# Kernel tuning notes

Measured on AMD Instinct MI355X. Metric: run time of the kernel, lower is better.

Reference implementation:

```python
"""One inference step of a hybrid decoder trunk with parallel head groups (Hymba-style).

Each layer: adaLN(c)-modulated RMSNorm -> ONE combined input projection whose columns
are partitioned into [pool group u (POOL_WIDTH) | retention q | k | v | gate (RET_WIDTH each)].
Mixer A: causal multi-scale pooling over four channel groups (trailing windows 2,4,8,16,
cumulative-sum form, mean minus the token itself, per-group linear map, per-channel scale).
Mixer B: multi-scale retention (per-head decay gamma_h, rotary rotation of q/k,
chunkwise-recurrent form with per-token causal decay mask, per-head group norm, swish gate).
Both outputs are concatenated and sent through ONE output projection, gated residual add.
Then adaLN-modulated RMSNorm -> gated MLP whose gate branch passes a causal depthwise
conv (width 3) before SiLU -> gated residual add. Final RMSNorm.

Inputs:
  x_prompt (BATCH, SEQ, D_MODEL), x_sample (DEC_BATCH, DEC_SEQ, D_MODEL)
  c_prompt (BATCH, D_MODEL), c_sample (DEC_BATCH, D_MODEL)
  state_pool (DEPTH, DEC_BATCH, POOL_BUF, POOL_WIDTH)       last 15 pooling-input rows
  state_ret  (DEPTH, DEC_BATCH, RET_HEADS, RET_HEAD_DIM, RET_HEAD_DIM)  retention matrix state
  state_conv (DEPTH, DEC_BATCH, CONV_W-1, D_FF)             last 2 up-projected gate rows
  weights (leading DEPTH axis except g_final)
Output tuple:
  (y_prompt (BATCH, SEQ, D_MODEL),
   y_sample (DEC_BATCH, DEC_SEQ, D_MODEL),
   new_pool_prompt (DEPTH, BATCH, POOL_BUF, POOL_WIDTH),
   new_ret_prompt  (DEPTH, BATCH, RET_HEADS, RET_HEAD_DIM, RET_HEAD_DIM),
   new_conv_prompt (DEPTH, BATCH, CONV_W-1, D_FF),
   new_pool_sample (DEPTH, DEC_BATCH, POOL_BUF, POOL_WIDTH),
   new_ret_sample  (DEPTH, DEC_BATCH, RET_HEADS, RET_HEAD_DIM, RET_HEAD_DIM),
   new_conv_sample (DEPTH, DEC_BATCH, CONV_W-1, D_FF))
"""
import jax, jax.numpy as jnp
from jax import lax

D_MODEL = 1024
BATCH = 8
SEQ = 2048
DEPTH = 1
DEC_BATCH = 128
DEC_SEQ = 1
PAST_LEN = 16384

MIX_WIDTH = D_MODEL
POOL_WIDTH = MIX_WIDTH // 4
POOL_WINDOWS = (2, 4, 8, 16)
POOL_GROUPS = len(POOL_WINDOWS)
POOL_GROUP_DIM = POOL_WIDTH // POOL_GROUPS
POOL_BUF = max(POOL_WINDOWS) - 1
RET_WIDTH = MIX_WIDTH - POOL_WIDTH
RET_HEAD_DIM = 128
RET_HEADS = RET_WIDTH // RET_HEAD_DIM
RET_CHUNK = 128
ROPE_BASE = 10000.0
D_FF = ((8 * D_MODEL // 3 + 127) // 128) * 128
CONV_W = 3
N_MOD = 6
IN_COLS = POOL_WIDTH + 4 * RET_WIDTH
EPS = 1e-6
F32 = jnp.float32


def rmsnorm(x, g):
    xf = x.astype(F32)
    y = xf * lax.rsqrt(jnp.mean(xf * xf, axis=-1, keepdims=True) + EPS)
    return (y * g.astype(F32)).astype(x.dtype)


def rope(x, pos):
    half = x.shape[-1] // 2
    inv = ROPE_BASE ** (-jnp.arange(half, dtype=F32) / half)
    ang = pos.astype(F32)[:, None] * inv[None, :]
    cos, sin = jnp.cos(ang), jnp.sin(ang)
    x1, x2 = x[..., :half], x[..., half:]
    return jnp.concatenate([x1 * cos - x2 * sin, x1 * sin + x2 * cos], axis=-1)


def ret_log_gammas():
    return jnp.log(1.0 - jnp.exp2(-5.0 - jnp.arange(RET_HEADS, dtype=F32)))


def pool_mix(u_ext, pos0, w_pool, ls_pool):
    B = u_ext.shape[0]
    L = u_ext.shape[1] - POOL_BUF
    uf = u_ext.astype(F32)
    cs = jnp.concatenate([jnp.zeros_like(uf[:, :1]), jnp.cumsum(uf, axis=1)], axis=1)
    hi = POOL_BUF + 1 + jnp.arange(L)
    pos = pos0 + jnp.arange(L)
    u_new = uf[:, POOL_BUF:]
    outs = []
    for g, w in enumerate(POOL_WINDOWS):
        lo_c, hi_c = g * POOL_GROUP_DIM, (g + 1) * POOL_GROUP_DIM
        csg = cs[:, :, lo_c:hi_c]
        s = csg[:, hi] - csg[:, hi - w]
        cnt = jnp.minimum(w, pos + 1).astype(F32)
        outs.append(s / cnt[None, :, None] - u_new[:, :, lo_c:hi_c])
    p = jnp.stack(outs, axis=2)
    y = jnp.einsum('blgc,gcd->blgd', p, w_pool.astype(F32)).reshape(B, L, POOL_WIDTH)
    return y * ls_pool.astype(F32)


def retention(q, k, v, s0):
    B, H, L, d = q.shape
    C = RET_CHUNK if L % RET_CHUNK == 0 else L
    NC = L // C
    lg = ret_log_gammas()
    j = jnp.arange(C, dtype=F32)
    diff = j[:, None] - j[None, :]
    mask = jnp.where(diff >= 0, jnp.exp(lg[:, None, None] * jnp.maximum(diff, 0.0)), 0.0)
    q_dec = jnp.exp(lg[:, None] * (j + 1.0))[None, :, :, None]
    k_dec = jnp.exp(lg[:, None] * (C - 1.0 - j))[None, :, :, None]
    chunk_dec = jnp.exp(lg * C)[None, :, None, None]

    def step(s, qkv):
        qc, kc, vc = qkv
        att = jnp.einsum('bhid,bhjd->bhij', qc, kc) * mask
        o = (jnp.einsum('bhij,bhjd->bhid', att, vc)
             + jnp.einsum('bhik,bhkv->bhiv', qc, s) * q_dec)
        s_new = s * chunk_dec + jnp.einsum('bhjk,bhjv->bhkv', kc * k_dec, vc)
        return s_new, o

    split = lambda t: jnp.moveaxis(t.reshape(B, H, NC, C, d), 2, 0)
    s_fin, o = lax.scan(step, s0, (split(q), split(k), split(v)))
    o = jnp.moveaxis(o, 0, 2).reshape(B, H, L, d)
    return o, s_fin


def block(x, c, pool_prev, ret_prev, conv_prev, pos0,
          g_mix, g_ffn, w_ada, b_ada, w_in, w_pool, ls_pool, w_out,
          w_ffn_in, conv_w, conv_b, w_ffn_out):
    B, L, _ = x.shape
    mod = (jax.nn.silu(c.astype(F32)) @ w_ada + b_ada).reshape(B, N_MOD, 1, D_MODEL)
    sh_m, sc_m, gt_m, sh_f, sc_f, gt_f = (mod[:, i] for i in range(N_MOD))

    h = rmsnorm(x, g_mix) * (1.0 + sc_m) + sh_m
    z = h @ w_in
    P, R = POOL_WIDTH, RET_WIDTH
    u, q, k, v, gate = jnp.split(z, [P, P + R, P + 2 * R, P + 3 * R], axis=-1)

    u_ext = jnp.concatenate([pool_prev.astype(u.dtype), u], axis=1)
    pool_out = pool_mix(u_ext, pos0, w_pool, ls_pool)

    heads = lambda t: t.reshape(B, L, RET_HEADS, RET_HEAD_DIM).transpose(0, 2, 1, 3).astype(F32)
    pos = pos0 + jnp.arange(L)
    qh = rope(heads(q), pos)
    kh = rope(heads(k), pos) * (RET_HEAD_DIM ** -0.5)
    o, s_new = retention(qh, kh, heads(v), ret_prev.astype(F32))
    mu = jnp.mean(o, axis=-1, keepdims=True)
    var = jnp.mean(jnp.square(o - mu), axis=-1, keepdims=True)
    o = ((o - mu) * lax.rsqrt(var + EPS)).transpose(0, 2, 1, 3).reshape(B, L, RET_WIDTH)
    ret_out = jax.nn.silu(gate.astype(F32)) * o

    mix = jnp.concatenate([pool_out, ret_out], axis=-1) @ w_out
    x = x + gt_m * mix

    h = rmsnorm(x, g_ffn) * (1.0 + sc_f) + sh_f
    a, b = jnp.split(h @ w_ffn_in, [D_FF], axis=-1)
    a_ext = jnp.concatenate([conv_prev.astype(a.dtype), a], axis=1)
    acc = a_ext[:, 0:L] * conv_w[0]
    for i in range(1, CONV_W):
        acc = acc + a_ext[:, i:i + L] * conv_w[i]
    f = (jax.nn.silu(acc + conv_b) * b) @ w_ffn_out
    x = x + gt_f * f
    return x, u_ext[:, -POOL_BUF:], s_new, a_ext[:, -(CONV_W - 1):]


def setup_inputs(seed: int = 0) -> dict:
    key = jax.random.key(seed)
    ks = jax.random.split(key, 24)
    n = lambda k, s, scale: jax.random.normal(k, s, F32) * scale
    return {
        "x_prompt": n(ks[0], (BATCH, SEQ, D_MODEL), 1.0),
        "x_sample": n(ks[1], (DEC_BATCH, DEC_SEQ, D_MODEL), 1.0),
        "c_prompt": n(ks[2], (BATCH, D_MODEL), 1.0),
        "c_sample": n(ks[3], (DEC_BATCH, D_MODEL), 1.0),
        "state_pool": n(ks[4], (DEPTH, DEC_BATCH, POOL_BUF, POOL_WIDTH), 1.0),
        "state_ret": n(ks[5], (DEPTH, DEC_BATCH, RET_HEADS, RET_HEAD_DIM, RET_HEAD_DIM), 0.5),
        "state_conv": n(ks[6], (DEPTH, DEC_BATCH, CONV_W - 1, D_FF), 1.0),
        "g_mix": 1.0 + n(ks[7], (DEPTH, D_MODEL), 0.05),
        "g_ffn": 1.0 + n(ks[8], (DEPTH, D_MODEL), 0.05),
        "w_ada": n(ks[9], (DEPTH, D_MODEL, N_MOD * D_MODEL), 0.5 * D_MODEL ** -0.5),
        "b_ada": n(ks[10], (DEPTH, N_MOD * D_MODEL), 0.01),
        "w_in": n(ks[11], (DEPTH, D_MODEL, IN_COLS), D_MODEL ** -0.5),
        "w_pool": n(ks[12], (DEPTH, POOL_GROUPS, POOL_GROUP_DIM, POOL_GROUP_DIM), POOL_GROUP_DIM ** -0.5),
        "ls_pool": 1.0 + n(ks[13], (DEPTH, POOL_WIDTH), 0.1),
        "w_out": n(ks[14], (DEPTH, MIX_WIDTH, D_MODEL), MIX_WIDTH ** -0.5),
        "w_ffn_in": n(ks[15], (DEPTH, D_MODEL, 2 * D_FF), D_MODEL ** -0.5),
        "conv_w": n(ks[16], (DEPTH, CONV_W, D_FF), CONV_W ** -0.5),
        "conv_b": n(ks[17], (DEPTH, D_FF), 0.01),
        "w_ffn_out": n(ks[18], (DEPTH, D_FF, D_MODEL), D_FF ** -0.5),
        "g_final": 1.0 + n(ks[19], (D_MODEL,), 0.05),
    }


def reference(x_prompt, x_sample, c_prompt, c_sample, state_pool, state_ret, state_conv,
              g_mix, g_ffn, w_ada, b_ada, w_in, w_pool, ls_pool, w_out,
              w_ffn_in, conv_w, conv_b, w_ffn_out, g_final):
    yp, ys = x_prompt, x_sample
    bp = x_prompt.shape[0]
    pp_pool, pp_ret, pp_conv, sp_pool, sp_ret, sp_conv = [], [], [], [], [], []
    for l in range(DEPTH):
        params = (g_mix[l], g_ffn[l], w_ada[l], b_ada[l], w_in[l], w_pool[l], ls_pool[l],
                  w_out[l], w_ffn_in[l], conv_w[l], conv_b[l], w_ffn_out[l])
        yp, a1, a2, a3 = block(yp, c_prompt,
                               jnp.zeros((bp, POOL_BUF, POOL_WIDTH), x_prompt.dtype),
                               jnp.zeros((bp, RET_HEADS, RET_HEAD_DIM, RET_HEAD_DIM), F32),
                               jnp.zeros((bp, CONV_W - 1, D_FF), x_prompt.dtype),
                               0, *params)
        ys, b1, b2, b3 = block(ys, c_sample, state_pool[l], state_ret[l], state_conv[l],
                               PAST_LEN, *params)
        pp_pool.append(a1); pp_ret.append(a2); pp_conv.append(a3)
        sp_pool.append(b1); sp_ret.append(b2); sp_conv.append(b3)
    yp = rmsnorm(yp, g_final)
    ys = rmsnorm(ys, g_final)
    return (yp, ys, jnp.stack(pp_pool), jnp.stack(pp_ret), jnp.stack(pp_conv),
            jnp.stack(sp_pool), jnp.stack(sp_ret), jnp.stack(sp_conv))
```

## Files before the change

kernel.hip:

```cpp
#include <hip/hip_runtime.h>
#include <hip/hip_cooperative_groups.h>
#include <cstdio>
#include <cstdint>
namespace cg = cooperative_groups;

#ifndef MK_MULTI_LAUNCH
#define MK_MULTI_LAUNCH 0
#endif
#ifndef MK_XCD_BARRIER
#define MK_XCD_BARRIER 1
#endif

namespace pg8 {
#define PG8_LAS __attribute__((address_space(3)))
typedef unsigned short bf16_t;
typedef short bf16x8 __attribute__((ext_vector_type(8)));
typedef float f32x4 __attribute__((ext_vector_type(4)));
typedef unsigned u32x4 __attribute__((ext_vector_type(4)));
constexpr int BM = 256, BK = 64, HALF = 128, HTB = HALF * BK * 2  , STAGE_BYTES = 8 * HTB, NXCD = 8, WGM = 8;

__host__ __device__ __forceinline__ int lds_byte(int r, int c) { const int st = (r >> 4) * 2 + (c >> 5), rr = r & 15, cc = c & 31, ob = rr * 64 + cc * 2; return st * 1024 + (ob ^ (((ob >> 9) & 1) << 5)); }
__host__ __device__ __forceinline__ void stage_rc(int b, int& R, int& C) { const int st = b / 1024, sb = b % 1024, swz = sb ^ (((sb >> 9) & 1) << 5); R = (st >> 1) * 16 + swz / 64; C = (st & 1) * 32 + (swz % 64) / 2; }
__host__ __device__ __forceinline__ int perm32(int rho) { const int n = rho >> 4, i = rho & 15; return 8 * (i >> 2) + 4 * n + (i & 3); }

// ... 96 lines not shown
            PG8_LDB(B0, 1, 0); PG8_SCHED; PG8_LDA(At, 1, 0); PG8_STAGE(PG8_SA(0, 1), a2 + hstep, voffA);
            PG8_WAIT_L(8); PG8_BAR; PG8_WAIT_L(0); PG8_MMA(0, 0, At, B0); PG8_BAR; PG8_SCHED;
            PG8_LDB(B1, 1, 1); PG8_STAGE(PG8_SB(1, 0), b3, voffB);
            PG8_BAR; PG8_WAIT_L(0); PG8_MMA(0, 1, At, B1); PG8_BAR;
            PG8_LDA(At, 1, 1); PG8_STAGE(PG8_SA(1, 0), a3, voffA);
            PG8_BAR; PG8_WAIT_L(0); PG8_MMA(1, 0, At, B0); PG8_BAR; PG8_SCHED;
            PG8_STAGE(PG8_SB(1, 1), b3 + hstep, voffB);
            PG8_WAIT_V(6); PG8_BAR; PG8_MMA(1, 1, At, B1); PG8_BAR;
            }
        }
        if constexpr (ALIGN_EPI) { if (wr == 0) PG8_BAR; }
        if constexpr (!Epi::AFTER_DRAIN) { E(acc, cur, wr, wc, fr, fq); S.done(cur); }
        if (!has_next) break;
#pragma unroll
        for (int a = 0; a < 2; ++a)
#pragma unroll
            for (int b = 0; b < 2; ++b)
#pragma unroll
                for (int m = 0; m < 4; ++m)
#pragma unroll
                    for (int n = 0; n < 2; ++n) acc[a][b][m][n] = (f32x4){0.f, 0.f, 0.f, 0.f};
        cur = nxt; cA = nA; cB = nB; ++ui;
        if constexpr (ALIGN_EPI) { if (wr == 1) PG8_BAR; }
    }
    PG8_WAIT_V(0);
    if constexpr (!ALIGN_EPI) { if (wr == 0) PG8_BAR; }
    PG8_BAR;
    if constexpr (Epi::AFTER_DRAIN) { E.fused(acc, cur, wr, wc, fr, fq, lds, wid, lane); S.done(cur); }
#undef PG8_SA
#undef PG8_SB
#undef PG8_STAGE
#undef PG8_LDA
#undef PG8_LDB
#undef PG8_MMA
#undef PG8_WAIT_V
#undef PG8_WAIT_L
#undef PG8_BAR
#undef PG8_SCHED
}
}

#define LAS __attribute__((address_space(3)))
typedef unsigned short bf16_t;
typedef float f32x4 __attribute__((ext_vector_type(4)));
typedef short bf16x8 __attribute__((ext_vector_type(8)));
typedef unsigned u32x4 __attribute__((ext_vector_type(4)));
typedef unsigned u32x2 __attribute__((ext_vector_type(2)));

constexpr int D = 1024, BP = 8, SEQ = 2048, MP = BP * SEQ, BS = 128, MR = MP + BS, MPAD = 16640;
constexpr int PW = 256, RW = 768, NH = 6, HD = 128, INC = 3328, DFF = 2816, NFF = 5632, NMODC = 6 * D;
constexpr int NCH = SEQ / 128, NBH = BP * NH;
constexpr float EPS = 1e-6f;
constexpr size_t O_YP = 0, O_YS = 16777216, O_PP = 16908288, O_RP = 16939008, O_CP = 17725440, O_PS = 17770496, O_RS = 18262016, O_CS = 30844928, O_END = 31565824;
constexpr size_t MiB = 1u << 20;
constexpr size_t WS_CTL = 0, WS_MOD = 1 * MiB, WS_ROPE = 5 * MiB, WS_VS = 7 * MiB, WS_WIN = 8 * MiB, WS_WOUT = 15 * MiB, WS_WFI = 17 * MiB, WS_WFO = 28 * MiB,
                 WS_HALO = 34 * MiB, WS_RA = 40 * MiB, WS_RB = 73 * MiB, WS_U = 106 * MiB, WS_GATE = 115 * MiB, WS_Q = 140 * MiB, WS_K = 165 * MiB,
                 WS_KT = 190 * MiB, WS_VT = 214 * MiB, WS_G = 140 * MiB, WS_END = 238 * MiB;
constexpr size_t HALO_N = (size_t)65 * 2 * DFF;
constexpr int LDS_BYTES = 147456;
constexpr int LDS_X = 131072;
constexpr int NPHASE = 11;

__device__ __forceinline__ float bf2f(unsigned v) { return __uint_as_float(v << 16); }
__device__ __forceinline__ unsigned f2bf(float f) { unsigned u = __float_as_uint(f); return (u + 0x7fffu + ((u >> 16) & 1u)) >> 16; }
__device__ __forceinline__ unsigned pk2(float lo, float hi) { return pg8::cvt_pk_bf16(lo, hi); }
__device__ __forceinline__ float silu_f(float x) { return x / (1.f + __expf(-x)); }
__device__ __forceinline__ float wave_sum(float v) {
#pragma unroll
    for (int o = 1; o < 64; o <<= 1) v += __shfl_xor(v, o);
    return v;
}
__device__ __forceinline__ float lg2_gamma(int h) { return log2f(1.0f - exp2f(-5.0f - (float)h)); }
__device__ __forceinline__ f32x4 mfma16(bf16x8 a, bf16x8 b, f32x4 c) { return __builtin_amdgcn_mfma_f32_16x16x32_bf16(a, b, c, 0, 0, 0); }
#define BLOCK_SYNC() do { asm volatile("s_waitcnt vmcnt(0) lgkmcnt(0)" ::: "memory"); __builtin_amdgcn_s_barrier(); asm volatile("" ::: "memory"); } while (0)
#define LDS_SYNC() do { asm volatile("s_waitcnt lgkmcnt(0)" ::: "memory"); __builtin_amdgcn_s_barrier(); asm volatile("" ::: "memory"); } while (0)

template <int MAP> __device__ __forceinline__ int wrow_map(int c) {
    if (MAP == 1) return (c & ~127) | (32 * ((c & 63) >> 4) + 16 * ((c & 127) >> 6) + (c & 15));
    if (MAP == 2) { const int a = c < DFF ? c : c - DFF; return 256 * (a >> 7) + (c < DFF ? 0 : 128) + (a & 127); }
    return c;
}
template <int MAP> __device__ __forceinline__ void p0_transpose_item(const float* __restrict__ W, int K, int N, bf16_t* __restrict__ WT, LAS float* scr, int item, int lane) {
    const int nblk = N / 32, kb = item / nblk, nb = item % nblk, k0 = 64 * kb, n0 = 32 * nb;
#pragma unroll 8
    for (int i = 0; i < 32; ++i) { const int kk = 2 * i + (lane >> 5); scr[kk * 33 + (lane & 31)] = W[(size_t)(k0 + kk) * N + n0 + (lane & 31)]; }
    asm volatile("s_waitcnt lgkmcnt(0)" ::: "memory");
    const int c = lane & 7;
#pragma unroll
    for (int j = 0; j < 4; ++j) { const int n = (lane >> 3) + 8 * j; const LAS float* s = scr + (8 * c) * 33 + n;
        u32x4 o; o.x = pk2(s[0 * 33], s[1 * 33]); o.y = pk2(s[2 * 33], s[3 * 33]); o.z = pk2(s[4 * 33], s[5 * 33]); o.w = pk2(s[6 * 33], s[7 * 33]);
        *(u32x4*)(WT + (size_t)wrow_map<MAP>(n0 + n) * K + k0 + 8 * c) = o; }
    asm volatile("s_waitcnt lgkmcnt(0)" ::: "memory");
}

__device__ __forceinline__ void phase0(LAS unsigned char* lds, int G, const float* c_p, const float* c_s, const float* w_ada, const float* b_ada,
                                       const float* w_in, const float* w_out, const float* w_fi, const float* w_fo,
                                       float* mod, float* rope, bf16_t* WTin, bf16_t* WTout, bf16_t* WTfi, bf16_t* WTfo) {
    const int tid = threadIdx.x, lane = tid & 63, w = __builtin_amdgcn_readfirstlane(tid >> 6), fr = lane & 15, fq = lane >> 4;
    LAS float* red = (LAS float*)lds;
    for (int it = blockIdx.x; it < NMODC / 32; it += G) {
        const int n0 = it * 32;
        f32x4 acc[9][2];
#pragma unroll
        for (int mt = 0; mt < 9; ++mt) { acc[mt][0] = (f32x4){0.f, 0.f, 0.f, 0.f}; acc[mt][1] = (f32x4){0.f, 0.f, 0.f, 0.f}; }
#pragma unroll 1
        for (int ks = 0; ks < 4; ++ks) {
            const int k0 = 128 * w + 32 * ks + fq * 8;
            bf16x8 bfr[2];
#pragma unroll
            for (int nt = 0; nt < 2; ++nt) {
                const float* wp = w_ada + (size_t)k0 * NMODC + n0 + 16 * nt + fr;
                float t[8];
#pragma unroll
                for (int j = 0; j < 8; ++j) t[j] = wp[(size_t)j * NMODC];
                u32x4 pk; pk.x = pk2(t[0], t[1]); pk.y = pk2(t[2], t[3]); pk.z = pk2(t[4], t[5]); pk.w = pk2(t[6], t[7]);
                bfr[nt] = __builtin_bit_cast(bf16x8, pk);
            }
#pragma unroll
            for (int mt = 0; mt < 9; ++mt) {
                const int row = 16 * mt + fr;
                u32x4 pk = (u32x4){0u, 0u, 0u, 0u};
                if (row < BP + BS) {
                    const float* cp = (row < BP ? c_p + (size_t)row * D : c_s + (size_t)(row - BP) * D) + k0;
                    const f32x4 a0 = *(const f32x4*)cp, a1 = *(const f32x4*)(cp + 4);
                    pk.x = pk2(silu_f(a0[0]), silu_f(a0[1])); pk.y = pk2(silu_f(a0[2]), silu_f(a0[3]));
                    pk.z = pk2(silu_f(a1[0]), silu_f(a1[1])); pk.w = pk2(silu_f(a1[2]), silu_f(a1[3]));
                }
                const bf16x8 afr = __builtin_bit_cast(bf16x8, pk);
                acc[mt][0] = mfma16(afr, bfr[0], acc[mt][0]);
                acc[mt][1] = mfma16(afr, bfr[1], acc[mt][1]);
            }
        }
#pragma unroll 1
        for (int r = 0; r < 8; ++r) {
            if (w == r) {
#pragma unroll
                for (int mt = 0; mt < 9; ++mt)
#pragma unroll
                    for (int nt = 0; nt < 2; ++nt)
#pragma unroll
                        for (int j = 0; j < 4; ++j) { const int idx = (16 * mt + 4 * fq + j) * 32 + 16 * nt + fr; red[idx] = (r == 0 ? 0.f : red[idx]) + acc[mt][nt][j]; }
            }
            LDS_SYNC();
        }
        for (int idx = tid; idx < (BP + BS) * 32; idx += 512) { const int row = idx >> 5, c = idx & 31; mod[(size_t)row * NMODC + n0 + c] = red[idx] + b_ada[n0 + c]; }
        LDS_SYNC();
    }
    {
        LAS float* scr = (LAS float*)(lds + w * 16384);
        const int gw = blockIdx.x * 8 + w, NGW = G * 8;
        constexpr int I_IN = (D / 64) * (INC / 32), I_OUT = (D / 64) * (D / 32), I_FI = (D / 64) * (NFF / 32), I_FO = (DFF / 64) * (D / 32);
        constexpr int NITEMS = I_IN + I_OUT + I_FI + I_FO;
        for (int it = NITEMS - 1 - gw; it >= 0; it -= NGW) {
            int r = it;
            if (r < I_IN) { p0_transpose_item<1>(w_in, D, INC, WTin, scr, r, lane); continue; } r -= I_IN;
            if (r < I_OUT) { p0_transpose_item<0>(w_out, D, D, WTout, scr, r, lane); continue; } r -= I_OUT;
            if (r < I_FI) { p0_transpose_item<2>(w_fi, D, NFF, WTfi, scr, r, lane); continue; } r -= I_FI;
            p0_transpose_item<0>(w_fo, DFF, D, WTfo, scr, r, lane);
        }
    }
    for (int idx = blockIdx.x * 512 + tid; idx < (SEQ + 1) * 64; idx += G * 512) {
        const int ps = idx >> 6, i = idx & 63;
        const double pos = ps == SEQ ? 16384.0 : (double)ps;
        const double inv = exp(-(double)i * (9.210340371976184 / 64.0));
        double s, c; sincos(pos * inv, &s, &c);
        rope[(size_t)ps * 128 + i] = (float)c; rope[(size_t)ps * 128 + 64 + i] = (float)s;
    }
}

template <int MODE> __device__ __forceinline__ void norm_phase(int G, const float* xp, const float* xs, const float* gvec, const float* mod, int sh_i, int sc_i, bf16_t* H, float* outy) {
    const int tid = threadIdx.x, lane = tid & 63, w = tid >> 6;
    const int gw = blockIdx.x * 8 + w, NGW = G * 8;
    const int nrows = MODE == 2 ? MR : MPAD;
    for (int r = gw; r < nrows; r += NGW) {
        if (MODE != 2 && r >= MR) {
            u32x2* o = (u32x2*)(H + (size_t)r * D) + lane;
#pragma unroll
            for (int j = 0; j < 4; ++j) o[64 * j] = (u32x2){0u, 0u};
            continue;
        }
        const float* src = MODE == 0 ? (r < MP ? xp + (size_t)r * D : xs + (size_t)(r - MP) * D) : outy + (size_t)r * D;
        const f32x4* xr = (const f32x4*)src + lane;
        f32x4 v[4]; float ss = 0.f;
#pragma unroll
        for (int j = 0; j < 4; ++j) { v[j] = xr[64 * j]; ss += (v[j][0] * v[j][0] + v[j][1] * v[j][1]) + (v[j][2] * v[j][2] + v[j][3] * v[j][3]); }
        const float rstd = rsqrtf(wave_sum(ss) * (1.f / D) + EPS);
        if (MODE == 2) {
            f32x4* o = (f32x4*)(outy + (size_t)r * D) + lane;
// ... 305 lines not shown
#pragma unroll
                for (int i = 0; i < 3; ++i) { const int idx = tid + 512 * i, rr = idx >> 5, c8 = idx & 31;
                    if (idx < 47 * 32) { LAS f32x4* dst = (LAS f32x4*)(ub + rr * 256 + c8 * 8);
                        dst[0] = (f32x4){bf2f(raw[i].x & 0xffffu), bf2f(raw[i].x >> 16), bf2f(raw[i].y & 0xffffu), bf2f(raw[i].y >> 16)};
                        dst[1] = (f32x4){bf2f(raw[i].z & 0xffffu), bf2f(raw[i].z >> 16), bf2f(raw[i].w & 0xffffu), bf2f(raw[i].w >> 16)}; } }
                LDS_SYNC();
                { const int ch = tid & 255, gg = ch >> 6, wn = 2 << gg;
#pragma unroll 1
                  for (int i = 0; i < 16; ++i) { const int tt = (tid >> 8) * 16 + i; float s = 0.f;
                      for (int k = 0; k < wn; ++k) s += ub[(15 + tt - k) * 256 + ch];
                      const int cnt = min(wn, t0 + tt + 1);
                      pb[tt * 256 + ch] = s / (float)cnt - ub[(15 + tt) * 256 + ch]; } }
            } else {
                const int s0i = (it - MP / 32) * 8;
                ntok = 8; row0 = MP + s0i;
                const int sidx = tid >> 6, c4 = tid & 63, bs = s0i + sidx, wn = 2 << (c4 >> 4);
                f32x4 hv[15];
#pragma unroll
                for (int j = 0; j < 15; ++j) hv[j] = *(const f32x4*)(state_pool + ((size_t)bs * 15 + j) * PW + 4 * c4);
                const u32x2 ur = *(const u32x2*)(U + (size_t)(MP + bs) * PW + 4 * c4);
                const f32x4 un = (f32x4){bf2f(ur.x & 0xffffu), bf2f(ur.x >> 16), bf2f(ur.y & 0xffffu), bf2f(ur.y >> 16)};
                f32x4 sm = un;
#pragma unroll
                for (int j = 0; j < 15; ++j) { if (j >= 16 - wn) sm = sm + hv[j];
                    if (j >= 1) *(f32x4*)(out + O_PS + ((size_t)bs * 15 + j - 1) * PW + 4 * c4) = hv[j]; }
                *(LAS f32x4*)(pb + sidx * 256 + 4 * c4) = sm * (1.0f / (float)wn) - un;
            }
            LDS_SYNC();
            const int per = ntok >> 1;
            for (int tt = half * per; tt < (half + 1) * per; ++tt) {
                const LAS f32x4* pp = (const LAS f32x4*)(pb + tt * 256 + g * 64);
                float y = 0.f;
#pragma unroll
                for (int c4 = 0; c4 < 16; ++c4) { const f32x4 p4 = pp[c4]; y += p4[0] * wc[4 * c4] + p4[1] * wc[4 * c4 + 1] + p4[2] * wc[4 * c4 + 2] + p4[3] * wc[4 * c4 + 3]; }
                MIX[(size_t)(row0 + tt) * D + g * 64 + d] = (bf16_t)f2bf(y * ls);
            }
            LDS_SYNC();
        }
    }
}

template <int K> __device__ __forceinline__ void sample_proj_item(LAS unsigned char* lds, int item, const bf16_t* A, const bf16_t* Bt, const float* base, const float* mod, int gate_i, float* outy) {
    constexpr int KS = K / 8, NST = KS / 32, NB = 6;
    const int tid = threadIdx.x, w = __builtin_amdgcn_readfirstlane(tid >> 6);
    int lf = tid & 63; asm volatile("" : "+v"(lf));
    const int fr = lf & 15, fq = lf >> 4;
    const int n0 = (item >> 1) * 16, m0 = (item & 1) * 64;
    const bf16_t* ap = A + (size_t)(MP + m0 + fr) * K + w * KS + fq * 8;
    const bf16_t* bp = Bt + (size_t)(n0 + fr) * K + w * KS + fq * 8;
    f32x4 acc[4];
#pragma unroll
    for (int mt = 0; mt < 4; ++mt) acc[mt] = (f32x4){0.f, 0.f, 0.f, 0.f};
#pragma unroll
    for (int s0 = 0; s0 < NST; s0 += NB) {
        bf16x8 bfr[NB], afr[NB][4];
#pragma unroll
        for (int i = 0; i < NB; ++i) if (s0 + i < NST) { bfr[i] = *(const bf16x8*)(bp + (s0 + i) * 32);
#pragma unroll
            for (int mt = 0; mt < 4; ++mt) afr[i][mt] = *(const bf16x8*)(ap + (size_t)(16 * mt) * K + (s0 + i) * 32); }
#pragma unroll
        for (int i = 0; i < NB; ++i) if (s0 + i < NST) {
#pragma unroll
            for (int mt = 0; mt < 4; ++mt) acc[mt] = mfma16(bfr[i], afr[i][mt], acc[mt]);
        }
    }
    LAS f32x4* xr = (LAS f32x4*)lds;
#pragma unroll
    for (int mt = 0; mt < 4; ++mt) xr[(w * 4 + mt) * 64 + lf] = acc[mt];
    LDS_SYNC();
    if (tid < 256) {
        const int mt = tid >> 6;
        f32x4 v = xr[mt * 64 + lf];
#pragma unroll
        for (int ww = 1; ww < 8; ++ww) v = v + xr[(ww * 4 + mt) * 64 + lf];
        const int m = m0 + 16 * mt + fr, c = n0 + 4 * fq;
        const f32x4 bv = *(const f32x4*)(base + (size_t)m * D + c), gv = *(const f32x4*)(mod + (size_t)(BP + m) * NMODC + gate_i * D + c);
        *(f32x4*)(outy + (size_t)(MP + m) * D + c) = bv + gv * v;
    }
    LDS_SYNC();
}

constexpr int RT_STRIDE = 272, RT_TILE = 128 * RT_STRIDE;
__device__ __forceinline__ bf16x8 rt_frag(const LAS unsigned char* tile, int row, int kel) { return *(const LAS bf16x8*)(tile + row * RT_STRIDE + kel * 2); }
__device__ __forceinline__ void phase4(LAS unsigned char* lds, int G, const bf16_t* Q, const bf16_t* Kb, const bf16_t* VT, const bf16_t* SPREV, const bf16_t* GATE, bf16_t* MIX,
                                       const bf16_t* WTout, const float* x_s, const float* mod, float* outy) {
    const int tid = threadIdx.x, lane = tid & 63, w = __builtin_amdgcn_readfirstlane(tid >> 6), wr = w >> 2, wc = w & 3, fr = lane & 15, fq = lane >> 4;
    LAS unsigned char* Tq = lds; LAS unsigned char* Tk = lds + RT_TILE; LAS unsigned char* Tv = lds + 2 * RT_TILE; LAS unsigned char* Ts = lds + 3 * RT_TILE;
    LAS float* red1 = (LAS float*)(lds + 4 * RT_TILE); LAS float* red2 = red1 + 512;
    for (int it = blockIdx.x; it < NBH * NCH + D / 8; it += G) {
        if (it >= NBH * NCH) { sample_proj_item<D>(lds, it - NBH * NCH, MIX, WTout, x_s, mod, 2, outy); continue; }
        const int bh = it / NCH, c = it % NCH, b = bh / NH, h = bh % NH;
        int lf = lane; asm volatile("" : "+v"(lf));
        const int fr = lf & 15, fq = lf >> 4;
        const float lg = lg2_gamma(h);
        const size_t row0 = (size_t)b * SEQ + c * 128;
#pragma unroll
        for (int i = 0; i < 4; ++i) {
            const int idx = tid + 512 * i, row = idx >> 4, ch = idx & 15;
            const u32x4 vq = *(const u32x4*)(Q + (row0 + row) * RW + h * HD + ch * 8);
            const u32x4 vk = *(const u32x4*)(Kb + (row0 + row) * RW + h * HD + ch * 8);
            const u32x4 vv = *(const u32x4*)(VT + ((size_t)bh * HD + row) * SEQ + c * 128 + ch * 8);
            const u32x4 vs = *(const u32x4*)(SPREV + (((size_t)bh * NCH + c) * HD + row) * HD + ch * 8);
            *(LAS u32x4*)(Tq + row * RT_STRIDE + ch * 16) = vq; *(LAS u32x4*)(Tk + row * RT_STRIDE + ch * 16) = vk;
            *(LAS u32x4*)(Tv + row * RT_STRIDE + ch * 16) = vv; *(LAS u32x4*)(Ts + row * RT_STRIDE + ch * 16) = vs;
        }
        BLOCK_SYNC();
        f32x4 sa[4][2], o[4][2];
#pragma unroll
        for (int mt = 0; mt < 4; ++mt)
#pragma unroll
            for (int nt = 0; nt < 2; ++nt) { sa[mt][nt] = (f32x4){0.f, 0.f, 0.f, 0.f}; o[mt][nt] = sa[mt][nt]; }
#pragma unroll 1
        for (int ks = 0; ks < 4; ++ks) {
            bf16x8 a[4], bk[2], bs[2];
#pragma unroll
            for (int mt = 0; mt < 4; ++mt) a[mt] = rt_frag(Tq, 64 * wr + 16 * mt + fr, ks * 32 + fq * 8);
#pragma unroll
            for (int nt = 0; nt < 2; ++nt) { bk[nt] = rt_frag(Tk, 32 * wc + 16 * nt + fr, ks * 32 + fq * 8); bs[nt] = rt_frag(Ts, 32 * wc + 16 * nt + fr, ks * 32 + fq * 8); }
#pragma unroll
            for (int mt = 0; mt < 4; ++mt)
#pragma unroll
                for (int nt = 0; nt < 2; ++nt) { sa[mt][nt] = mfma16(a[mt], bk[nt], sa[mt][nt]); o[mt][nt] = mfma16(a[mt], bs[nt], o[mt][nt]); }
        }
        LDS_SYNC();
#pragma unroll
        for (int mt = 0; mt < 4; ++mt)
#pragma unroll
            for (int j = 0; j < 4; ++j) {
                const int i = 64 * wr + 16 * mt + 4 * fq + j;
                const float qd = exp2f((float)(i + 1) * lg);
#pragma unroll
                for (int nt = 0; nt < 2; ++nt) {
                    const int jj = 32 * wc + 16 * nt + fr, dl = i - jj;
                    const float mv = dl >= 0 ? sa[mt][nt][j] * exp2f((float)dl * lg) : 0.f;
                    *(LAS bf16_t*)(Tk + i * RT_STRIDE + jj * 2) = (bf16_t)f2bf(mv);
                    o[mt][nt][j] *= qd;
                }
                asm volatile("" ::: "memory");
            }
        LDS_SYNC();
#pragma unroll 1
        for (int ks = 0; ks < 4; ++ks) {
            if (32 * ks > 64 * wr + 63) continue;
            bf16x8 a[4], bv[2];
#pragma unroll
            for (int mt = 0; mt < 4; ++mt) a[mt] = rt_frag(Tk, 64 * wr + 16 * mt + fr, ks * 32 + fq * 8);
#pragma unroll
            for (int nt = 0; nt < 2; ++nt) bv[nt] = rt_frag(Tv, 32 * wc + 16 * nt + fr, ks * 32 + fq * 8);
#pragma unroll
            for (int mt = 0; mt < 4; ++mt)
#pragma unroll
                for (int nt = 0; nt < 2; ++nt) o[mt][nt] = mfma16(a[mt], bv[nt], o[mt][nt]);
        }
#pragma unroll
        for (int mt = 0; mt < 4; ++mt)
#pragma unroll
            for (int j = 0; j < 4; ++j) {
                float s = o[mt][0][j] + o[mt][1][j];
                s += __shfl_xor(s, 1); s += __shfl_xor(s, 2); s += __shfl_xor(s, 4); s += __shfl_xor(s, 8);
                if (fr == 0) red1[(64 * wr + 16 * mt + 4 * fq + j) * 4 + wc] = s;
            }
        LDS_SYNC();
#pragma unroll
        for (int mt = 0; mt < 4; ++mt)
#pragma unroll
            for (int j = 0; j < 4; ++j) {
                const int i = 64 * wr + 16 * mt + 4 * fq + j;
                const f32x4 rs = *(const LAS f32x4*)(red1 + i * 4);
                const float mu = ((rs[0] + rs[1]) + (rs[2] + rs[3])) * (1.f / HD);
                o[mt][0][j] -= mu; o[mt][1][j] -= mu;
                float s = o[mt][0][j] * o[mt][0][j] + o[mt][1][j] * o[mt][1][j];
                s += __shfl_xor(s, 1); s += __shfl_xor(s, 2); s += __shfl_xor(s, 4); s += __shfl_xor(s, 8);
                if (fr == 0) red2[i * 4 + wc] = s;
            }
        LDS_SYNC();
#pragma unroll
        for (int mt = 0; mt < 4; ++mt)
#pragma unroll
            for (int j = 0; j < 4; ++j) {
                const int i = 64 * wr + 16 * mt + 4 * fq + j;
                const f32x4 rs = *(const LAS f32x4*)(red2 + i * 4);
                const float rstd = rsqrtf(((rs[0] + rs[1]) + (rs[2] + rs[3])) * (1.f / HD) + EPS);
#pragma unroll
                for (int nt = 0; nt < 2; ++nt) {
                    const int dv = 32 * wc + 16 * nt + fr;
                    const float gt = bf2f(GATE[(row0 + i) * RW + h * HD + dv]);
                    MIX[(row0 + i) * D + PW + h * HD + dv] = (bf16_t)f2bf(o[mt][nt][j] * rstd * gt);
                }
                asm volatile("" ::: "memory");
            }
        BLOCK_SYNC();
    }
}

__device__ __forceinline__ void phase_fix(LAS unsigned char* lds, int G, const float* AT, const float* AH, const float* BH, const float* cw, const float* cb, bf16_t* Gb,
                                          const bf16_t* WTfo, const float* mod, float* outy) {
    for (int it = G - 1 - (int)blockIdx.x; it < D / 8; it += G) sample_proj_item<DFF>(lds, it, Gb, WTfo, outy + (size_t)MP * D, mod, 5, outy);
    const int total = 64 * 2 * DFF;
    for (int idx = blockIdx.x * 512 + threadIdx.x; idx < total; idx += G * 512) {
        const int pm = idx / (2 * DFF), rem = idx % (2 * DFF), rr = rem / DFF, c = rem % DFF;
        if ((pm & 7) == 0) continue;
        const float a_m1 = rr == 0 ? AT[((size_t)(pm - 1) * 2 + 1) * DFF + c] : AH[((size_t)pm * 2 + 0) * DFF + c];
        const float a_m2 = rr == 0 ? AT[((size_t)(pm - 1) * 2 + 0) * DFF + c] : AT[((size_t)(pm - 1) * 2 + 1) * DFF + c];
        const float a0 = AH[((size_t)pm * 2 + rr) * DFF + c], bb = BH[((size_t)pm * 2 + rr) * DFF + c];
        const float cv = cw[c] * a_m2 + cw[DFF + c] * a_m1 + cw[2 * DFF + c] * a0 + cb[c];
        Gb[((size_t)pm * 256 + rr) * DFF + c] = (bf16_t)f2bf(silu_f(cv) * bb);
    }
}

#define XB_TMO      128
#define XB_XCNT(j)  (256  + 64 * (j))
#define XB_XSUB(j)  (1280 + 64 * (j))
#define XB_XGEN(j)  (2304 + 64 * (j))
#define XB_TOP      3328
#define XB_TOPGEN   3392
#define XCD_BAR_WORDS 3456
#define XB_SPIN_CAP (1u << 18)

__device__ __forceinline__ unsigned xb_ld(unsigned* p)              { return __hip_atomic_load(p, __ATOMIC_RELAXED, __HIP_MEMORY_SCOPE_AGENT); }
__device__ __forceinline__ unsigned xb_add(unsigned* p, unsigned v) { return __hip_atomic_fetch_add(p, v, __ATOMIC_RELAXED, __HIP_MEMORY_SCOPE_AGENT); }
__device__ __forceinline__ unsigned xb_xcc_id() { return (unsigned)__builtin_amdgcn_s_getreg((3 << 11) | 20) & 0xFu; }
#define XB_SPIN(cond, bar) do { unsigned _sp = 0; while (cond) { __builtin_amdgcn_s_sleep(1); \
    if ((++_sp & 255u) == 0u) { if (xb_ld(&(bar)[XB_TMO])) break; if (_sp > XB_SPIN_CAP) { atomicAdd(&(bar)[XB_TMO], 1u); break; } } } } while (0)

struct XcdBarrier {
    unsigned* bar; unsigned x;
    volatile LAS unsigned* st;
};

__device__ __forceinline__ XcdBarrier xcd_barrier_post(unsigned* bar, volatile LAS unsigned* st) {
    XcdBarrier b; b.bar = bar; b.x = xb_xcc_id(); b.st = st;
    if (threadIdx.x == 0) (void)xb_add(&bar[XB_XCNT(b.x)], 1u);
    return b;
}
__device__ __forceinline__ void xcd_barrier_complete(unsigned* bar, unsigned x, unsigned& nloc, unsigned& nx) {
    const unsigned G = gridDim.x * gridDim.y * gridDim.z;
    unsigned sum, cnt, mine, sp = 0u;
    for (;;) {
        sum = 0u; cnt = 0u; mine = 0u;
#pragma unroll
        for (unsigned j = 0; j < 16; ++j) { const unsigned c = xb_ld(&bar[XB_XCNT(j)]); sum += c; cnt += (c > 0u) ? 1u : 0u; mine = (j == x) ? c : mine; }
        if (sum == G) break;
        __builtin_amdgcn_s_sleep(1);
        if ((++sp & 255u) == 0u) { if (xb_ld(&bar[XB_TMO])) break; if (sp > XB_SPIN_CAP) { atomicAdd(&bar[XB_TMO], 1u); break; } }
    }
    nloc = mine > 0u ? mine : 1u; nx = cnt > 0u ? cnt : 1u;
}

__device__ __forceinline__ void xcd_barrier(const XcdBarrier& b) {
    asm volatile("s_waitcnt vmcnt(0)" ::: "memory");
    __syncthreads();
    if (threadIdx.x == 0) {
        unsigned* bar = b.bar;
        __builtin_amdgcn_s_waitcnt(0);
        unsigned nloc = b.st[0], nx = b.st[1];
        if (nloc == 0u) { xcd_barrier_complete(bar, b.x, nloc, nx); b.st[0] = nloc; b.st[1] = nx; }
        const unsigned old = xb_add(&bar[XB_XSUB(b.x)], 1u);
        const unsigned gen = old / nloc;
        if (old + 1u == (gen + 1u) * nloc) {
            __builtin_amdgcn_fence(__ATOMIC_RELEASE, "agent");
            asm volatile("s_waitcnt vmcnt(0)" ::: "memory");
            const unsigned og = xb_add(&bar[XB_TOP], 1u);
            const unsigned tg = og / nx;
            if (og + 1u == (tg + 1u) * nx) xb_add(&bar[XB_TOPGEN], 1u);
            else XB_SPIN(xb_ld(&bar[XB_TOPGEN]) == tg, bar);
            __builtin_amdgcn_fence(__ATOMIC_ACQUIRE, "agent");
            xb_add(&bar[XB_XGEN(b.x)], 1u);
            asm volatile("s_waitcnt vmcnt(0)" ::: "memory");
        } else {
            XB_SPIN(xb_ld(&bar[XB_XGEN(b.x)]) == gen, bar);
            __builtin_amdgcn_fence(__ATOMIC_ACQUIRE, "agent");
            asm volatile("s_waitcnt vmcnt(0)" ::: "memory");
        }
    }
    __syncthreads();
// ... 118 lines not shown
```

Before: 876.8 us.

## Prefetch next retention chunk into registers and transpose MFMA outputs for vector stores

The retention phase now loads the next work item's Q/K/V/state tiles into registers while the current chunk computes, so global load latency is hidden behind MFMA work. Operands of the MFMAs are swapped so each lane holds four consecutive columns, which lets the decay-mask writes, the group-norm reductions and the gated MIX stores use packed vector accesses and fewer shuffles. Gate values are fetched early, and the sample projection items are moved out of the main loop and assigned in reverse block order. The weight-transpose loads are batched into registers and another loop is unrolled further. This raises register pressure (16 extra u32x4 per thread), which may lower occupancy.

```diff
diff --git a/kernel.hip b/kernel.hip
--- a/kernel.hip
+++ b/kernel.hip
@@ -202,8 +202,11 @@
 }
 template <int MAP> __device__ __forceinline__ void p0_transpose_item(const float* __restrict__ W, int K, int N, bf16_t* __restrict__ WT, LAS float* scr, int item, int lane) {
     const int nblk = N / 32, kb = item / nblk, nb = item % nblk, k0 = 64 * kb, n0 = 32 * nb;
-#pragma unroll 8
-    for (int i = 0; i < 32; ++i) { const int kk = 2 * i + (lane >> 5); scr[kk * 33 + (lane & 31)] = W[(size_t)(k0 + kk) * N + n0 + (lane & 31)]; }
+    float tv[32];
+#pragma unroll
+    for (int i = 0; i < 32; ++i) { const int kk = 2 * i + (lane >> 5); tv[i] = W[(size_t)(k0 + kk) * N + n0 + (lane & 31)]; }
+#pragma unroll
+    for (int i = 0; i < 32; ++i) { const int kk = 2 * i + (lane >> 5); scr[kk * 33 + (lane & 31)] = tv[i]; }
     asm volatile("s_waitcnt lgkmcnt(0)" ::: "memory");
     const int c = lane & 7;
 #pragma unroll
@@ -223,7 +226,7 @@
         f32x4 acc[9][2];
 #pragma unroll
         for (int mt = 0; mt < 9; ++mt) { acc[mt][0] = (f32x4){0.f, 0.f, 0.f, 0.f}; acc[mt][1] = (f32x4){0.f, 0.f, 0.f, 0.f}; }
-#pragma unroll 1
+#pragma unroll 2
         for (int ks = 0; ks < 4; ++ks) {
             const int k0 = 128 * w + 32 * ks + fq * 8;
             bf16x8 bfr[2];
@@ -695,13 +698,26 @@
 
 constexpr int RT_STRIDE = 272, RT_TILE = 128 * RT_STRIDE;
 __device__ __forceinline__ bf16x8 rt_frag(const LAS unsigned char* tile, int row, int kel) { return *(const LAS bf16x8*)(tile + row * RT_STRIDE + kel * 2); }
+__device__ __forceinline__ void p4_issue(u32x4 (&pf)[16], int it, int tid, const bf16_t* Q, const bf16_t* Kb, const bf16_t* VT, const bf16_t* SPREV) {
+    const int bh = it / NCH, c = it % NCH, b = bh / NH, h = bh % NH;
+    const size_t row0 = (size_t)b * SEQ + c * 128;
+#pragma unroll
+    for (int i = 0; i < 4; ++i) {
+        const int idx = tid + 512 * i, row = idx >> 4, ch = idx & 15;
+        pf[i]      = *(const u32x4*)(Q + (row0 + row) * RW + h * HD + ch * 8);
+        pf[4 + i]  = *(const u32x4*)(Kb + (row0 + row) * RW + h * HD + ch * 8);
+        pf[8 + i]  = *(const u32x4*)(VT + ((size_t)bh * HD + row) * SEQ + c * 128 + ch * 8);
+        pf[12 + i] = *(const u32x4*)(SPREV + (((size_t)bh * NCH + c) * HD + row) * HD + ch * 8);
+    }
+}
 __device__ __forceinline__ void phase4(LAS unsigned char* lds, int G, const bf16_t* Q, const bf16_t* Kb, const bf16_t* VT, const bf16_t* SPREV, const bf16_t* GATE, bf16_t* MIX,
                                        const bf16_t* WTout, const float* x_s, const float* mod, float* outy) {
-    const int tid = threadIdx.x, lane = tid & 63, w = __builtin_amdgcn_readfirstlane(tid >> 6), wr = w >> 2, wc = w & 3, fr = lane & 15, fq = lane >> 4;
+    const int tid = threadIdx.x, lane = tid & 63, w = __builtin_amdgcn_readfirstlane(tid >> 6), wr = w >> 2, wc = w & 3;
     LAS unsigned char* Tq = lds; LAS unsigned char* Tk = lds + RT_TILE; LAS unsigned char* Tv = lds + 2 * RT_TILE; LAS unsigned char* Ts = lds + 3 * RT_TILE;
     LAS float* red1 = (LAS float*)(lds + 4 * RT_TILE); LAS float* red2 = red1 + 512;
-    for (int it = blockIdx.x; it < NBH * NCH + D / 8; it += G) {
-        if (it >= NBH * NCH) { sample_proj_item<D>(lds, it - NBH * NCH, MIX, WTout, x_s, mod, 2, outy); continue; }
+    u32x4 pf[16];
+    if ((int)blockIdx.x < NBH * NCH) p4_issue(pf, blockIdx.x, tid, Q, Kb, VT, SPREV);
+    for (int it = blockIdx.x; it < NBH * NCH; it += G) {
         const int bh = it / NCH, c = it % NCH, b = bh / NH, h = bh % NH;
         int lf = lane; asm volatile("" : "+v"(lf));
         const int fr = lf & 15, fq = lf >> 4;
@@ -710,14 +726,16 @@
 #pragma unroll
         for (int i = 0; i < 4; ++i) {
             const int idx = tid + 512 * i, row = idx >> 4, ch = idx & 15;
-            const u32x4 vq = *(const u32x4*)(Q + (row0 + row) * RW + h * HD + ch * 8);
-            const u32x4 vk = *(const u32x4*)(Kb + (row0 + row) * RW + h * HD + ch * 8);
-            const u32x4 vv = *(const u32x4*)(VT + ((size_t)bh * HD + row) * SEQ + c * 128 + ch * 8);
-            const u32x4 vs = *(const u32x4*)(SPREV + (((size_t)bh * NCH + c) * HD + row) * HD + ch * 8);
-            *(LAS u32x4*)(Tq + row * RT_STRIDE + ch * 16) = vq; *(LAS u32x4*)(Tk + row * RT_STRIDE + ch * 16) = vk;
-            *(LAS u32x4*)(Tv + row * RT_STRIDE + ch * 16) = vv; *(LAS u32x4*)(Ts + row * RT_STRIDE + ch * 16) = vs;
-        }
-        BLOCK_SYNC();
+            *(LAS u32x4*)(Tq + row * RT_STRIDE + ch * 16) = pf[i]; *(LAS u32x4*)(Tk + row * RT_STRIDE + ch * 16) = pf[4 + i];
+            *(LAS u32x4*)(Tv + row * RT_STRIDE + ch * 16) = pf[8 + i]; *(LAS u32x4*)(Ts + row * RT_STRIDE + ch * 16) = pf[12 + i];
+        }
+        LDS_SYNC();
+        if (it + G < NBH * NCH) p4_issue(pf, it + G, tid, Q, Kb, VT, SPREV);
+        u32x2 gt[4][2];
+#pragma unroll
+        for (int mt = 0; mt < 4; ++mt)
+#pragma unroll
+            for (int nt = 0; nt < 2; ++nt) gt[mt][nt] = *(const u32x2*)(GATE + (row0 + 64 * wr + 16 * mt + fr) * RW + h * HD + 32 * wc + 16 * nt + 4 * fq);
         f32x4 sa[4][2], o[4][2];
 #pragma unroll
         for (int mt = 0; mt < 4; ++mt)
@@ -733,24 +751,23 @@
 #pragma unroll
             for (int mt = 0; mt < 4; ++mt)
 #pragma unroll
-                for (int nt = 0; nt < 2; ++nt) { sa[mt][nt] = mfma16(a[mt], bk[nt], sa[mt][nt]); o[mt][nt] = mfma16(a[mt], bs[nt], o[mt][nt]); }
-        }
-        LDS_SYNC();
-#pragma unroll
-        for (int mt = 0; mt < 4; ++mt)
-#pragma unroll
-            for (int j = 0; j < 4; ++j) {
-                const int i = 64 * wr + 16 * mt + 4 * fq + j;
-                const float qd = exp2f((float)(i + 1) * lg);
-#pragma unroll
-                for (int nt = 0; nt < 2; ++nt) {
-                    const int jj = 32 * wc + 16 * nt + fr, dl = i - jj;
-                    const float mv = dl >= 0 ? sa[mt][nt][j] * exp2f((float)dl * lg) : 0.f;
-                    *(LAS bf16_t*)(Tk + i * RT_STRIDE + jj * 2) = (bf16_t)f2bf(mv);
-                    o[mt][nt][j] *= qd;
-                }
-                asm volatile("" ::: "memory");
-            }
+                for (int nt = 0; nt < 2; ++nt) { sa[mt][nt] = mfma16(bk[nt], a[mt], sa[mt][nt]); o[mt][nt] = mfma16(bs[nt], a[mt], o[mt][nt]); }
+        }
+        LDS_SYNC();
+#pragma unroll
+        for (int mt = 0; mt < 4; ++mt) {
+            const int i = 64 * wr + 16 * mt + fr;
+            const float qd = exp2f((float)(i + 1) * lg);
+#pragma unroll
+            for (int nt = 0; nt < 2; ++nt) {
+                const int j0 = 32 * wc + 16 * nt + 4 * fq;
+                float mv[4];
+#pragma unroll
+                for (int e = 0; e < 4; ++e) { const int dl = i - (j0 + e); mv[e] = dl >= 0 ? sa[mt][nt][e] * exp2f((float)dl * lg) : 0.f; }
+                *(LAS u32x2*)(Tk + i * RT_STRIDE + j0 * 2) = (u32x2){pk2(mv[0], mv[1]), pk2(mv[2], mv[3])};
+                o[mt][nt] = o[mt][nt] * qd;
+            }
+        }
         LDS_SYNC();
 #pragma unroll 1
         for (int ks = 0; ks < 4; ++ks) {
@@ -763,47 +780,46 @@
 #pragma unroll
             for (int mt = 0; mt < 4; ++mt)
 #pragma unroll
-                for (int nt = 0; nt < 2; ++nt) o[mt][nt] = mfma16(a[mt], bv[nt], o[mt][nt]);
-        }
-#pragma unroll
-        for (int mt = 0; mt < 4; ++mt)
-#pragma unroll
-            for (int j = 0; j < 4; ++j) {
-                float s = o[mt][0][j] + o[mt][1][j];
-                s += __shfl_xor(s, 1); s += __shfl_xor(s, 2); s += __shfl_xor(s, 4); s += __shfl_xor(s, 8);
-                if (fr == 0) red1[(64 * wr + 16 * mt + 4 * fq + j) * 4 + wc] = s;
-            }
-        LDS_SYNC();
-#pragma unroll
-        for (int mt = 0; mt < 4; ++mt)
-#pragma unroll
-            for (int j = 0; j < 4; ++j) {
-                const int i = 64 * wr + 16 * mt + 4 * fq + j;
-                const f32x4 rs = *(const LAS f32x4*)(red1 + i * 4);
-                const float mu = ((rs[0] + rs[1]) + (rs[2] + rs[3])) * (1.f / HD);
-                o[mt][0][j] -= mu; o[mt][1][j] -= mu;
-                float s = o[mt][0][j] * o[mt][0][j] + o[mt][1][j] * o[mt][1][j];
-                s += __shfl_xor(s, 1); s += __shfl_xor(s, 2); s += __shfl_xor(s, 4); s += __shfl_xor(s, 8);
-                if (fr == 0) red2[i * 4 + wc] = s;
-            }
-        LDS_SYNC();
-#pragma unroll
-        for (int mt = 0; mt < 4; ++mt)
-#pragma unroll
-            for (int j = 0; j < 4; ++j) {
-                const int i = 64 * wr + 16 * mt + 4 * fq + j;
-                const f32x4 rs = *(const LAS f32x4*)(red2 + i * 4);
-                const float rstd = rsqrtf(((rs[0] + rs[1]) + (rs[2] + rs[3])) * (1.f / HD) + EPS);
-#pragma unroll
-                for (int nt = 0; nt < 2; ++nt) {
-                    const int dv = 32 * wc + 16 * nt + fr;
-                    const float gt = bf2f(GATE[(row0 + i) * RW + h * HD + dv]);
-                    MIX[(row0 + i) * D + PW + h * HD + dv] = (bf16_t)f2bf(o[mt][nt][j] * rstd * gt);
-                }
-                asm volatile("" ::: "memory");
-            }
-        BLOCK_SYNC();
-    }
+                for (int nt = 0; nt < 2; ++nt) o[mt][nt] = mfma16(bv[nt], a[mt], o[mt][nt]);
+        }
+#pragma unroll
+        for (int mt = 0; mt < 4; ++mt) {
+            float s = ((o[mt][0][0] + o[mt][0][1]) + (o[mt][0][2] + o[mt][0][3])) + ((o[mt][1][0] + o[mt][1][1]) + (o[mt][1][2] + o[mt][1][3]));
+            s += __shfl_xor(s, 16); s += __shfl_xor(s, 32);
+            if (fq == 0) red1[(64 * wr + 16 * mt + fr) * 4 + wc] = s;
+        }
+        LDS_SYNC();
+#pragma unroll
+        for (int mt = 0; mt < 4; ++mt) {
+            const int i = 64 * wr + 16 * mt + fr;
+            const f32x4 rs = *(const LAS f32x4*)(red1 + i * 4);
+            const float mu = ((rs[0] + rs[1]) + (rs[2] + rs[3])) * (1.f / HD);
+            o[mt][0] = o[mt][0] - mu; o[mt][1] = o[mt][1] - mu;
+            float s = 0.f;
+#pragma unroll
+            for (int nt = 0; nt < 2; ++nt)
+#pragma unroll
+                for (int e = 0; e < 4; ++e) s += o[mt][nt][e] * o[mt][nt][e];
+            s += __shfl_xor(s, 16); s += __shfl_xor(s, 32);
+            if (fq == 0) red2[i * 4 + wc] = s;
+        }
+        LDS_SYNC();
+#pragma unroll
+        for (int mt = 0; mt < 4; ++mt) {
+            const int i = 64 * wr + 16 * mt + fr;
+            const f32x4 rs = *(const LAS f32x4*)(red2 + i * 4);
+            const float rstd = rsqrtf(((rs[0] + rs[1]) + (rs[2] + rs[3])) * (1.f / HD) + EPS);
+#pragma unroll
+            for (int nt = 0; nt < 2; ++nt) {
+                const u32x2 g2 = gt[mt][nt];
+                const f32x4 y = o[mt][nt] * rstd;
+                *(u32x2*)(MIX + (row0 + i) * D + PW + h * HD + 32 * wc + 16 * nt + 4 * fq) =
+                    (u32x2){pk2(y[0] * bf2f(g2.x & 0xffffu), y[1] * bf2f(g2.x >> 16)), pk2(y[2] * bf2f(g2.y & 0xffffu), y[3] * bf2f(g2.y >> 16))};
+            }
+        }
+        LDS_SYNC();
+    }
+    for (int it = G - 1 - (int)blockIdx.x; it < D / 8; it += G) sample_proj_item<D>(lds, it, MIX, WTout, x_s, mod, 2, outy);
 }
 
 __device__ __forceinline__ void phase_fix(LAS unsigned char* lds, int G, const float* AT, const float* AH, const float* BH, const float* cw, const float* cb, bf16_t* Gb,
```

After: 844.8 us. 3.6% less time.
